# Kernel tuning notes

Hardware: AMD Instinct MI355X
Metric: run time of the kernel (lower is better)

## Reference

```python
"""Hybrid YOCO-style decoder trunk (causal).

Layers 0..N_A-1: dilated sliding-window attention (LongNet mixture of dilations) + ConvFFN.
After the last such layer one shared K/V is projected from the residual stream.
Layers N_A..DEPTH-1: differential attention (Diff-Transformer) reading the shared K/V + ConvFFN.
Every sub-layer uses sandwich RMSNorm; one T5 relative-position bias table is shared by all layers.
Input x: (BATCH, SEQ, D_MODEL) float32. Output: (BATCH, SEQ, D_MODEL).
"""
import math
import jax, jax.numpy as jnp
from jax import lax

D_MODEL = 1024
BATCH = 8
SEQ = 4096
DEPTH = 2

N_A_LAYERS = (DEPTH + 1) // 2
N_B_LAYERS = DEPTH - N_A_LAYERS
HEAD_DIM = 64
N_HEADS = D_MODEL // (2 * HEAD_DIM)
DIL_GROUPS = ((128, 1), (512, 4), (2048, 16))
N_GROUPS = len(DIL_GROUPS)
ATTN_BLOCK = 128
DIFF_V_DIM = 2 * HEAD_DIM
D_FF = ((8 * D_MODEL // 3 + 127) // 128) * 128
CONV_WIDTH = 3
NUM_BUCKETS = 32
MAX_DISTANCE = 2048
RMS_EPS = 1e-6
SUBLN_EPS = 1e-5


def rms_norm(x, g, eps=RMS_EPS):
    xf = x.astype(jnp.float32)
    y = xf * lax.rsqrt(jnp.mean(xf * xf, axis=-1, keepdims=True) + eps)
    return (y * g.astype(jnp.float32)).astype(x.dtype)


def rel_bias(table, dist):
    n = jnp.maximum(dist, 0)
    max_exact = NUM_BUCKETS // 2
    nf = jnp.maximum(n, 1).astype(jnp.float32)
    large = max_exact + (jnp.log(nf / max_exact) / math.log(MAX_DISTANCE / max_exact)
                         * (NUM_BUCKETS - max_exact)).astype(jnp.int32)
    large = jnp.minimum(large, NUM_BUCKETS - 1)
    bucket = jnp.where(n < max_exact, n, large)
    return jnp.take(table, bucket, axis=1).astype(jnp.float32)


def dilated_group_attention(q, k, v, table, window, dilation):
    b, s, h, dh = q.shape
    r = dilation
    n = s // r
    wu = window // dilation
    nb = -(-n // ATTN_BLOCK)
    n_p = nb * ATTN_BLOCK

    def to_blocks(t):
        t = t.reshape(b, n, r, h, dh)
        t = jnp.pad(t, ((0, 0), (0, n_p - n), (0, 0), (0, 0), (0, 0)))
        return t.reshape(b, nb, ATTN_BLOCK, r, h, dh)

    def with_prev(t):
        prev = jnp.pad(t, ((0, 0), (1, 0), (0, 0), (0, 0), (0, 0), (0, 0)))[:, :-1]
        return jnp.concatenate([prev, t], axis=2)

    qb = to_blocks(q)
    kc = with_prev(to_blocks(k))
    vc = with_prev(to_blocks(v))

    qi = jnp.arange(ATTN_BLOCK)[:, None]
    ki = jnp.arange(2 * ATTN_BLOCK)[None, :]
    dist_u = qi + ATTN_BLOCK - ki
    band = (dist_u >= 0) & (dist_u <= wu)
    has_prev = (jnp.arange(nb)[:, None, None] > 0) | (ki[None] >= ATTN_BLOCK)
    mask = band[None] & has_prev
    bias = rel_bias(table, dist_u * r)

    logits = jnp.einsum('bnqrhd,bnkrhd->bnrhqk', qb, kc,
                        preferred_element_type=jnp.float32) * (dh ** -0.5) + bias[None, None, None]
    logits = jnp.where(mask[None, :, None, None], logits, -jnp.inf)
    m = jnp.max(logits, axis=-1, keepdims=True)
    p = jnp.exp(logits - m)
    den = jnp.sum(p, axis=-1, keepdims=True)
    o = jnp.einsum('bnrhqk,bnkrhd->bnqrhd', p / den, vc.astype(jnp.float32))
    lse = (m + jnp.log(den))[..., 0]

    o = o.reshape(b, n_p, r, h, dh)[:, :n].reshape(b, s, h, dh)
    lse = lse.transpose(0, 1, 4, 2, 3).reshape(b, n_p, r, h)[:, :n].reshape(b, s, h)
    return o, lse


def dilated_mixer(x, w_in, w_out, table):
    b, s, _ = x.shape
    proj = (x @ w_in).reshape(b, s, N_GROUPS, 3, N_HEADS, HEAD_DIM)
    outs, lses = [], []
    for g, (window, dil) in enumerate(DIL_GROUPS):
        o, lse = dilated_group_attention(proj[:, :, g, 0], proj[:, :, g, 1], proj[:, :, g, 2],
                                         table, window, dil)
        outs.append(o)
        lses.append(lse)
    alpha = jax.nn.softmax(jnp.stack(lses, axis=-1), axis=-1)
    o = jnp.einsum('gbshd,bshg->bshd', jnp.stack(outs), alpha)
    return o.reshape(b, s, N_HEADS * HEAD_DIM).astype(x.dtype) @ w_out


def diff_mixer(x, k_sh, v_sh, w_q, lq1, lk1, lq2, lk2, subln_g, w_out, table, lambda_init):
    b, s, _ = x.shape
    q = (x @ w_q).reshape(b, s, N_HEADS, 2, HEAD_DIM)
    f32 = jnp.float32
    lam = (jnp.exp(jnp.sum(lq1.astype(f32) * lk1.astype(f32)))
           - jnp.exp(jnp.sum(lq2.astype(f32) * lk2.astype(f32))) + lambda_init)
    nq = s // ATTN_BLOCK
    qb = q.reshape(b, nq, ATTN_BLOCK, N_HEADS, 2, HEAD_DIM).transpose(1, 0, 2, 3, 4, 5)
    kpos = jnp.arange(s)
    scale = HEAD_DIM ** -0.5

    def block(args):
        i, qblk = args
        qpos = i * ATTN_BLOCK + jnp.arange(ATTN_BLOCK)
        dist = qpos[:, None] - kpos[None, :]
        bias = rel_bias(table, dist)
        logits = jnp.einsum('bqhcd,bkhcd->bhcqk', qblk, k_sh,
                            preferred_element_type=f32) * scale + bias[None, :, None]
        logits = jnp.where(dist >= 0, logits, -jnp.inf)
        p = jax.nn.softmax(logits, axis=-1)
        a = p[:, :, 0] - lam * p[:, :, 1]
        return jnp.einsum('bhqk,bkhe->bqhe', a, v_sh.astype(f32))

    o = lax.map(block, (jnp.arange(nq), qb))
    o = o.transpose(1, 0, 2, 3, 4).reshape(b, s, N_HEADS, DIFF_V_DIM)
    o = rms_norm(o, subln_g, SUBLN_EPS) * (1.0 - lambda_init)
    return o.reshape(b, s, N_HEADS * DIFF_V_DIM).astype(x.dtype) @ w_out


def conv_ffn(x, w_up, conv_w, conv_b, w_down):
    s = x.shape[1]
    u = x @ w_up
    up = jnp.pad(u, ((0, 0), (CONV_WIDTH - 1, 0), (0, 0)))
    c = conv_b
    for j in range(CONV_WIDTH):
        c = c + conv_w[j] * up[:, j:j + s]
    gate, val = jnp.split(c, 2, axis=-1)
    return (jax.nn.gelu(gate, approximate=False) * val) @ w_down


def setup_inputs(seed: int = 0) -> dict:
    key = jax.random.key(seed)
    ks = jax.random.split(key, 20)
    f32 = jnp.float32
    D = D_MODEL
    qkv_a = N_GROUPS * 3 * N_HEADS * HEAD_DIM
    a_width = N_HEADS * HEAD_DIM
    qk_b = N_HEADS * 2 * HEAD_DIM
    v_b = N_HEADS * DIFF_V_DIM
    nrm = lambda k, shp: jax.random.normal(k, shp, f32)
    return {
        'x': nrm(ks[0], (BATCH, SEQ, D)),
        'rel_bias_table': 0.2 * nrm(ks[1], (N_HEADS, NUM_BUCKETS)),
        'norm_g': 1.0 + 0.05 * nrm(ks[2], (DEPTH, 4, D)),
        'w_in_a': nrm(ks[3], (N_A_LAYERS, D, qkv_a)) * D ** -0.5,
        'w_out_a': nrm(ks[4], (N_A_LAYERS, a_width, D)) * a_width ** -0.5,
        'kv_norm_g': 1.0 + 0.05 * nrm(ks[5], (D,)),
        'w_k_shared': nrm(ks[6], (D, qk_b)) * D ** -0.5,
        'w_v_shared': nrm(ks[7], (D, v_b)) * D ** -0.5,
        'w_q_b': nrm(ks[8], (N_B_LAYERS, D, qk_b)) * D ** -0.5,
        'lam_q1': 0.1 * nrm(ks[9], (N_B_LAYERS, HEAD_DIM)),
        'lam_k1': 0.1 * nrm(ks[10], (N_B_LAYERS, HEAD_DIM)),
        'lam_q2': 0.1 * nrm(ks[11], (N_B_LAYERS, HEAD_DIM)),
        'lam_k2': 0.1 * nrm(ks[12], (N_B_LAYERS, HEAD_DIM)),
        'subln_g': 1.0 + 0.05 * nrm(ks[13], (N_B_LAYERS, DIFF_V_DIM)),
        'w_out_b': nrm(ks[14], (N_B_LAYERS, v_b, D)) * v_b ** -0.5,
        'w_up': nrm(ks[15], (DEPTH, D, 2 * D_FF)) * D ** -0.5,
        'conv_w': nrm(ks[16], (DEPTH, CONV_WIDTH, 2 * D_FF)) * CONV_WIDTH ** -0.5,
        'conv_b': 0.02 * nrm(ks[17], (DEPTH, 2 * D_FF)),
        'w_down': nrm(ks[18], (DEPTH, D_FF, D)) * D_FF ** -0.5,
    }


def reference(x, rel_bias_table, norm_g, w_in_a, w_out_a, kv_norm_g, w_k_shared, w_v_shared,
              w_q_b, lam_q1, lam_k1, lam_q2, lam_k2, subln_g, w_out_b, w_up, conv_w, conv_b,
              w_down):
    b, s, _ = x.shape
    h = x
    k_shared = None
    v_shared = None
    for layer in range(DEPTH):
        g = norm_g[layer]
        if layer < N_A_LAYERS:
            mix = dilated_mixer(rms_norm(h, g[0]), w_in_a[layer], w_out_a[layer], rel_bias_table)
        else:
            j = layer - N_A_LAYERS
            lambda_init = 0.8 - 0.6 * math.exp(-0.3 * layer)
            mix = diff_mixer(rms_norm(h, g[0]), k_shared, v_shared, w_q_b[j],
                             lam_q1[j], lam_k1[j], lam_q2[j], lam_k2[j], subln_g[j],
                             w_out_b[j], rel_bias_table, lambda_init)
        h = h + rms_norm(mix, g[1])
        ff = conv_ffn(rms_norm(h, g[2]), w_up[layer], conv_w[layer], conv_b[layer], w_down[layer])
        h = h + rms_norm(ff, g[3])
        if layer == N_A_LAYERS - 1:
            kv_src = rms_norm(h, kv_norm_g)
            k_shared = (kv_src @ w_k_shared).reshape(b, s, N_HEADS, 2, HEAD_DIM)
            v_shared = (kv_src @ w_v_shared).reshape(b, s, N_HEADS, DIFF_V_DIM)
    return h
```

## Files before the change

kernel.hip:

```cpp
#include <hip/hip_runtime.h>
#include <hip/hip_cooperative_groups.h>
#include <cstdio>
#include <cstdint>
namespace pg8 {
#define PG8_LAS __attribute__((address_space(3)))
typedef unsigned short bf16_t;
typedef short bf16x8 __attribute__((ext_vector_type(8)));
typedef float f32x4 __attribute__((ext_vector_type(4)));
typedef unsigned u32x4 __attribute__((ext_vector_type(4)));
constexpr int BM = 256, BK = 64, HALF = 128, HTB = HALF * BK * 2  , STAGE_BYTES = 8 * HTB, NXCD = 8, WGM = 8;

__host__ __device__ __forceinline__ int lds_byte(int r, int c) { const int st = (r >> 4) * 2 + (c >> 5), rr = r & 15, cc = c & 31, ob = rr * 64 + cc * 2; return st * 1024 + (ob ^ (((ob >> 9) & 1) << 5)); }
__host__ __device__ __forceinline__ void stage_rc(int b, int& R, int& C) { const int st = b / 1024, sb = b % 1024, swz = sb ^ (((sb >> 9) & 1) << 5); R = (st >> 1) * 16 + swz / 64; C = (st & 1) * 32 + (swz % 64) / 2; }
__host__ __device__ __forceinline__ int perm32(int rho) { const int n = rho >> 4, i = rho & 15; return 8 * (i >> 2) + 4 * n + (i & 3); }

struct Unit { int pm, pn; };
struct Gemm { const bf16_t* A; const bf16_t* Bt; int M, N, K; };

struct StaticOrder {
    int nM, nN, nwg, G, c;
    __host__ __device__ void init(int M, int N, int G_, int c_) { nM = M / BM; nN = N / BM; nwg = nM * nN; G = G_; c = c_; }
    __host__ __device__ bool next(int i, Unit& u) const {
        const long L = (long)i * G + c; if (L >= nwg) return false;
        int wgid = (int)L; { const int q = nwg / NXCD, r = nwg % NXCD, xcd = wgid % NXCD, off = wgid / NXCD; wgid = (xcd < r ? xcd * (q + 1) : r * (q + 1) + (xcd - r) * q) + off; }
// ... 205 lines not shown
#define LAUNDER_S(x) asm volatile("" : "+s"(x))
__device__ __forceinline__ unsigned f2bf(float f) { unsigned u = __builtin_bit_cast(unsigned, f); return (u + 0x7fffu + ((u >> 16) & 1u)) >> 16; }
__device__ __forceinline__ unsigned pk2(float lo, float hi) { return f2bf(lo) | (f2bf(hi) << 16); }
__device__ __forceinline__ float bflo(unsigned w) { return __uint_as_float(w << 16); }
__device__ __forceinline__ float bfhi(unsigned w) { return __uint_as_float(w & 0xffff0000u); }
__device__ __forceinline__ float wave_sum(float v) {
#pragma unroll
    for (int o = 1; o < 64; o <<= 1) v += __shfl_xor(v, o);
    return v;
}
__device__ __forceinline__ int t5_bucket(int n) {
    if (n < 16) return n;
    return 16 + (n >= 22) + (n >= 30) + (n >= 40) + (n >= 54) + (n >= 73) + (n >= 99) + (n >= 134) + (n >= 182) + (n >= 246) + (n >= 332) + (n >= 450) + (n >= 609) + (n >= 825) + (n >= 1117) + (n >= 1513);
}

#define PHASE_IDS \
    int tid_ = threadIdx.x; LAUNDER_V(tid_); const int lane = tid_ & 63, wave = __builtin_amdgcn_readfirstlane(tid_ >> 6); \
    const int G_ = gridDim.x, bx_ = blockIdx.x; const int vcu_ = (G_ % 8 == 0) ? (bx_ % 8) * (G_ / 8) + bx_ / 8 : bx_; \
    const int gw = vcu_ * NWAVES + wave, ngw = G_ * NWAVES, gtid = bx_ * NTHR + tid_, gstride = G_ * NTHR; \
    (void)lane; (void)wave; (void)gw; (void)ngw; (void)gtid; (void)gstride;

struct Args {
    const float* in[19]; float* out; unsigned char* ws; int ph_lo, ph_hi;
};

__device__ __forceinline__ void tr_item(const float* W, int K, int N, bf16* WT, int k0, int n0, int drow0, const float* gk, float cs, LAS float* scr, int lane) {
#pragma unroll 8
    for (int i = 0; i < 32; ++i) { const int kk = 2 * i + (lane >> 5); const float g = gk ? gk[k0 + kk] : 1.f;
        scr[kk * 33 + (lane & 31)] = W[(size_t)(k0 + kk) * N + n0 + (lane & 31)] * (g * cs); }
    LDS_WAIT(); asm volatile("" ::: "memory");
    const int c = lane & 7;
#pragma unroll
    for (int j = 0; j < 4; ++j) { const int n = (lane >> 3) + 8 * j; const LAS float* s = scr + (8 * c) * 33 + n;
        v4u o; o.x = pk2(s[0 * 33], s[1 * 33]); o.y = pk2(s[2 * 33], s[3 * 33]); o.z = pk2(s[4 * 33], s[5 * 33]); o.w = pk2(s[6 * 33], s[7 * 33]);
        *(v4u*)(WT + (size_t)(drow0 + n) * K + k0 + 8 * c) = o; }
    LDS_WAIT(); asm volatile("" ::: "memory");
}
__device__ __forceinline__ void tr_mat(int r, const float* W, int K, int N, bf16* WT, int rowoff, const float* gk, int kind, LAS float* scr, int lane) {
    const int nblk = N / 32, kb = r / nblk, nb = r % nblk, n0 = nb * 32; int dr = n0; float cs = 1.f;
    if (kind == 1) cs = ((n0 % 1536) < 512) ? C2 : 1.f;
    if (kind == 2) cs = C2;
    if (kind == 3) dr = (n0 < FF) ? 256 * (n0 / 128) + (n0 % 128) : 256 * ((n0 - FF) / 128) + 128 + ((n0 - FF) % 128);
    tr_item(W, K, N, WT, kb * 64, n0, dr + rowoff, gk, cs, scr, lane);
}

__device__ __forceinline__ void prologue(const Args& a, LAS unsigned char* lds) {
    PHASE_IDS
    LAS float* scr = (LAS float*)(lds + wave * 16384);
    unsigned char* ws = a.ws;
    const float* norm_g = a.in[2];
    constexpr int I_WIN = 16 * 144, I_WOA = 8 * 32, I_SQ = 16 * 32, I_UP = 16 * 176, I_DN = 44 * 32;
    constexpr int NITEMS = I_WIN + I_WOA + 4 * I_SQ + 2 * I_UP + 2 * I_DN;
    for (int it = gw; it < NITEMS; it += ngw) {
        int r = it;
        if (r < I_WIN) { tr_mat(r, a.in[3], DM, NQKVA, (bf16*)(ws + WS_WIN), 0, norm_g + 0 * DM, 1, scr, lane); continue; } r -= I_WIN;
        if (r < I_WOA) { tr_mat(r, a.in[4], AW, DM, (bf16*)(ws + WS_WOA), 0, nullptr, 0, scr, lane); continue; } r -= I_WOA;
        if (r < I_SQ) { tr_mat(r, a.in[6], DM, DM, (bf16*)(ws + WS_WKVQ), 0, a.in[5], 0, scr, lane); continue; } r -= I_SQ;
        if (r < I_SQ) { tr_mat(r, a.in[7], DM, DM, (bf16*)(ws + WS_WKVQ), 1024, a.in[5], 0, scr, lane); continue; } r -= I_SQ;
        if (r < I_SQ) { tr_mat(r, a.in[8], DM, DM, (bf16*)(ws + WS_WKVQ), 2048, norm_g + 4 * DM, 2, scr, lane); continue; } r -= I_SQ;
        if (r < I_SQ) { tr_mat(r, a.in[14], DM, DM, (bf16*)(ws + WS_WOB), 0, nullptr, 0, scr, lane); continue; } r -= I_SQ;
        if (r < I_UP) { tr_mat(r, a.in[15], DM, NUP, (bf16*)(ws + WS_WUP0), 0, norm_g + 2 * DM, 3, scr, lane); continue; } r -= I_UP;
        if (r < I_UP) { tr_mat(r, a.in[15] + (size_t)DM * NUP, DM, NUP, (bf16*)(ws + WS_WUP1), 0, norm_g + 6 * DM, 3, scr, lane); continue; } r -= I_UP;
        if (r < I_DN) { tr_mat(r, a.in[18], FF, DM, (bf16*)(ws + WS_WDN0), 0, nullptr, 0, scr, lane); continue; } r -= I_DN;
        tr_mat(r, a.in[18] + (size_t)FF * DM, FF, DM, (bf16*)(ws + WS_WDN1), 0, nullptr, 0, scr, lane);
    }
    { float* par = (float*)(ws + WS_PAR); const int gt0 = gw * 64 + lane, ngt0 = ngw * 64;
      for (int i = gt0; i < PAR_END; i += ngt0) { float v;
        if (i < PAR_CONVW) v = a.in[2][i]; else if (i < PAR_CONVB) v = a.in[16][i - PAR_CONVW]; else if (i < PAR_LAM) v = a.in[17][i - PAR_CONVB];
        else if (i < PAR_SUBG) { const int k = i - PAR_LAM; v = a.in[9 + (k >> 6)][k & 63]; } else v = a.in[13][i - PAR_SUBG];
        par[i] = v; } }
    const float* table = a.in[1];
    float* tabB = (float*)(ws + WS_TABB); float* tabA = (float*)(ws + WS_TABA);
    const int gt = gw * 64 + lane, ngt = ngw * 64;
    for (int i = gt; i < 8 * TABB_STRIDE; i += ngt) { const int h = i / TABB_STRIDE, d = i % TABB_STRIDE - 64; tabB[i] = d < 0 ? 0.f : table[h * 32 + t5_bucket(d)] * LOG2E; }
    for (int i = gt; i < 3 * 8 * 132; i += ngt) { const int g = i / (8 * 132), h = (i / 132) % 8, du = i % 132; const int r = 1 << (2 * g);
        tabA[i] = du <= 128 ? table[h * 32 + t5_bucket(du * r)] * LOG2E : 0.f; }
    const float* x = a.in[0]; bf16* XN = (bf16*)(ws + WS_XN);
    for (int m = gw; m < TOK; m += ngw) {
        const f32x4* xr = (const f32x4*)(x + (size_t)m * DM) + lane; f32x4 v[4]; float s = 0.f;
#pragma unroll
        for (int j = 0; j < 4; ++j) { v[j] = xr[64 * j]; s += (v[j].x * v[j].x + v[j].y * v[j].y) + (v[j].z * v[j].z + v[j].w * v[j].w); }
        const float rs = 1.f / sqrtf(wave_sum(s) * (1.f / DM) + RMS_EPS);
        v2u* o8 = (v2u*)(XN + (size_t)m * DM) + lane;
#pragma unroll
        for (int j = 0; j < 4; ++j) { v2u w; w.x = pk2(v[j].x * rs, v[j].y * rs); w.y = pk2(v[j].z * rs, v[j].w * rs); o8[64 * j] = w; }
    }
}

__device__ __forceinline__ void rowpass(const bf16* mix, const float* g, const float* hin, float* hout, bf16* xn) {
    PHASE_IDS
    for (int m = gw; m < TOK; m += ngw) {
        const v2u* mr = (const v2u*)(mix + (size_t)m * DM) + lane; f32x4 v[4]; float s = 0.f;
#pragma unroll
        for (int j = 0; j < 4; ++j) { const v2u w = mr[64 * j]; v[j] = (f32x4){bflo(w.x), bfhi(w.x), bflo(w.y), bfhi(w.y)};
            s += (v[j].x * v[j].x + v[j].y * v[j].y) + (v[j].z * v[j].z + v[j].w * v[j].w); }
        const float rs = 1.f / sqrtf(wave_sum(s) * (1.f / DM) + RMS_EPS);
        const f32x4* gr = (const f32x4*)g + lane; const f32x4* hr = (const f32x4*)(hin + (size_t)m * DM) + lane; f32x4* ho = (f32x4*)(hout + (size_t)m * DM) + lane;
        float s2 = 0.f;
#pragma unroll
        for (int j = 0; j < 4; ++j) { const f32x4 gv = gr[64 * j], hv = hr[64 * j]; v[j] = hv + v[j] * rs * gv; ho[64 * j] = v[j];
            s2 += (v[j].x * v[j].x + v[j].y * v[j].y) + (v[j].z * v[j].z + v[j].w * v[j].w); }
        if (xn) {
            const float rs2 = 1.f / sqrtf(wave_sum(s2) * (1.f / DM) + RMS_EPS);
            v2u* o8 = (v2u*)(xn + (size_t)m * DM) + lane;
#pragma unroll
            for (int j = 0; j < 4; ++j) { v2u w; w.x = pk2(v[j].x * rs2, v[j].y * rs2); w.y = pk2(v[j].z * rs2, v[j].w * rs2); o8[64 * j] = w; }
        }
    }
}

__device__ __forceinline__ void ld8(const bf16* p, float* f) { const v4u w = *(const v4u*)p; f[0] = bflo(w.x); f[1] = bfhi(w.x); f[2] = bflo(w.y); f[3] = bfhi(w.y); f[4] = bflo(w.z); f[5] = bfhi(w.z); f[6] = bflo(w.w); f[7] = bfhi(w.w); }

namespace da {
typedef short bf16x8 __attribute__((ext_vector_type(8)));
typedef short s16x4 __attribute__((ext_vector_type(4)));
typedef short v4i16_t __attribute__((ext_vector_type(4)));
typedef float f32x16 __attribute__((ext_vector_type(16)));
typedef float f32x2_t __attribute__((ext_vector_type(2))); typedef __bf16 bf16x2_t __attribute__((ext_vector_type(2)));
constexpr int KBUF = 0, VBUF = 32768, TABL = 65536, TABL_FLOATS = 128 + SEQ, XCH = 0;
__device__ __forceinline__ unsigned cvtpk(float lo, float hi) { f32x2_t v = {lo, hi}; bf16x2_t b = __builtin_convertvector(v, bf16x2_t); return __builtin_bit_cast(unsigned, b); }
__device__ __forceinline__ s16x4 vtr(const LAS unsigned char* p) { return __builtin_bit_cast(s16x4, __builtin_amdgcn_ds_read_tr16_b64_v4i16((LAS v4i16_t*)p)); }
__device__ __forceinline__ float swapmax(float v) { auto rr = __builtin_amdgcn_permlane32_swap(__float_as_uint(v), __float_as_uint(v), false, false); return fmaxf(__uint_as_float(rr[0]), __uint_as_float(rr[1])); }
__device__ __forceinline__ float swapsum(float v) { auto rr = __builtin_amdgcn_permlane32_swap(__float_as_uint(v), __float_as_uint(v), false, false); return __uint_as_float(rr[0]) + __uint_as_float(rr[1]); }
#define DA_CST0(r) (((r) & 3) + 8 * ((r) >> 2))

__device__ __forceinline__ void diff_unit(int b, int h, int qblk, const bf16* kvq, float lam, const float* subg, bf16* Ob, LAS unsigned char* lds, int wave, int lane) {
    const int r32 = lane & 31, hi = lane >> 5, qt = wave >> 1, c = wave & 1;
    const int q0 = qblk * 128 + qt * 32, NT = 2 * qblk + 2;
    const size_t rowb = (size_t)b * SEQ;
    const LAS float* tabL = (const LAS float*)(lds + TABL);
    bf16x8 qf[4];
    { const bf16* qp = kvq + (rowb + q0 + r32) * NKVQ + 2048 + h * 128 + c * 64 + hi * 8;
#pragma unroll
      for (int d0 = 0; d0 < 4; ++d0) qf[d0] = *(const bf16x8*)(qp + 16 * d0); }
    const bf16* ksrc = kvq + (rowb + lane) * NKVQ + h * 128 + wave * 8;
    const bf16* vsrc = kvq + (rowb + 16 * (wave & 3) + (lane >> 2)) * NKVQ + 1024 + h * 128 + (wave >> 2) * 32 + (lane & 3) * 8;
    const int sdst = wave * 1024 + lane * 16;
    const LAS unsigned char* vb0 = lds + VBUF + ((lane >> 4) & 1) * 32 + (lane & 3) * 8 + (4 * hi + ((lane & 15) >> 2)) * 64;
    f32x16 o[4];
#pragma unroll
    for (int i = 0; i < 4; ++i)
#pragma unroll
        for (int r = 0; r < 16; ++r) o[i][r] = 0.f;
    float m = -INFINITY, l = 0.f;
    v4u kr0, kr1, vr0, vr1;
    kr0 = *(const v4u*)ksrc; kr1 = *(const v4u*)(ksrc + 64); vr0 = *(const v4u*)vsrc; vr1 = *(const v4u*)(vsrc + 64);
    *(LAS v4u*)(lds + KBUF + sdst) = kr0; *(LAS v4u*)(lds + KBUF + 8192 + sdst) = kr1; *(LAS v4u*)(lds + VBUF + sdst) = vr0; *(LAS v4u*)(lds + VBUF + 8192 + sdst) = vr1;
    __syncthreads();
#pragma unroll 1
    for (int kt = 0; kt < NT; ++kt) {
        const int buf = kt & 1; const bool more = kt + 1 < NT;
        if (more) { const size_t off = (size_t)(kt + 1) * 64 * NKVQ; kr0 = *(const v4u*)(ksrc + off); kr1 = *(const v4u*)(ksrc + off + 64); vr0 = *(const v4u*)(vsrc + off); vr1 = *(const v4u*)(vsrc + off + 64); }
        if (64 * kt <= q0 + 31) {
            f32x16 p0, p1;
#pragma unroll
            for (int r = 0; r < 16; ++r) { p0[r] = 0.f; p1[r] = 0.f; }
            const LAS unsigned char* kb = lds + KBUF + buf * 16384 + (8 * c + hi) * 1024 + r32 * 16;
#pragma unroll
            for (int d0 = 0; d0 < 4; ++d0) { const bf16x8 a0 = *(const LAS bf16x8*)(kb + d0 * 2048), a1 = *(const LAS bf16x8*)(kb + d0 * 2048 + 512);
                p0 = __builtin_amdgcn_mfma_f32_32x32x16_bf16(a0, qf[d0], p0, 0, 0, 0); p1 = __builtin_amdgcn_mfma_f32_32x32x16_bf16(a1, qf[d0], p1, 0, 0, 0); }
            const int idx0 = q0 + r32 - 64 * kt - 4 * hi;
            const LAS float* tb = tabL + (128 - 59) + idx0;
#pragma unroll
            for (int r = 0; r < 16; ++r) { p0[r] += tb[59 - DA_CST0(r)]; p1[r] += tb[27 - DA_CST0(r)]; }
            if (64 * kt + 63 > q0) {
#pragma unroll
                for (int r = 0; r < 16; ++r) { if (DA_CST0(r) > idx0) p0[r] = -INFINITY; if (32 + DA_CST0(r) > idx0) p1[r] = -INFINITY; }
            }
            float rm = fmaxf(p0[0], p1[0]);
#pragma unroll
            for (int r = 1; r < 16; ++r) rm = fmaxf(rm, fmaxf(p0[r], p1[r]));
            rm = swapmax(rm);
            const float mn = fmaxf(m, rm); const float al = __builtin_amdgcn_exp2f(m - mn); m = mn;
            float ls = 0.f;
#pragma unroll
            for (int r = 0; r < 16; ++r) { p0[r] = __builtin_amdgcn_exp2f(p0[r] - mn); p1[r] = __builtin_amdgcn_exp2f(p1[r] - mn); ls += p0[r] + p1[r]; }
            l = l * al + ls;
#pragma unroll
            for (int i = 0; i < 4; ++i)
#pragma unroll
                for (int r = 0; r < 16; ++r) o[i][r] *= al;
            v4u pw[4];
#pragma unroll
            for (int x = 0; x < 4; ++x) { pw[0][x] = cvtpk(p0[2 * x], p0[2 * x + 1]); pw[1][x] = cvtpk(p0[8 + 2 * x], p0[9 + 2 * x]); pw[2][x] = cvtpk(p1[2 * x], p1[2 * x + 1]); pw[3][x] = cvtpk(p1[8 + 2 * x], p1[9 + 2 * x]); }
            const LAS unsigned char* vb = vb0 + buf * 16384;
#pragma unroll
            for (int db = 0; db < 4; ++db)
#pragma unroll
                for (int ks = 0; ks < 4; ++ks) { const s16x4 lo = vtr(vb + db * 4096 + ks * 1024), hh = vtr(vb + db * 4096 + ks * 1024 + 512);
                    const bf16x8 vf = (bf16x8){lo[0], lo[1], lo[2], lo[3], hh[0], hh[1], hh[2], hh[3]};
                    o[db] = __builtin_amdgcn_mfma_f32_32x32x16_bf16(vf, __builtin_bit_cast(bf16x8, pw[ks]), o[db], 0, 0, 0); }
        }
        if (more) { const int nb = (buf ^ 1) * 16384; *(LAS v4u*)(lds + KBUF + nb + sdst) = kr0; *(LAS v4u*)(lds + KBUF + nb + 8192 + sdst) = kr1; *(LAS v4u*)(lds + VBUF + nb + sdst) = vr0; *(LAS v4u*)(lds + VBUF + nb + 8192 + sdst) = vr1; }
        __syncthreads();
    }
    const float il = 1.f / swapsum(l);
    LAS float* xch = (LAS float*)(lds + XCH) + (qt * 64) * 64 + lane;
    if (c == 1) {
#pragma unroll
        for (int i = 0; i < 4; ++i)
#pragma unroll
            for (int r = 0; r < 16; ++r) xch[(i * 16 + r) * 64] = o[i][r] * il;
    }
    __syncthreads();
    if (c == 0) {
        float ss = 0.f;
#pragma unroll
        for (int i = 0; i < 4; ++i)
#pragma unroll
            for (int r = 0; r < 16; ++r) { const float v = o[i][r] * il - lam * xch[(i * 16 + r) * 64]; o[i][r] = v; ss += v * v; }
        ss = swapsum(ss);
        const float rs = 1.f / sqrtf(ss * (1.f / 128.f) + SUBLN_EPS) * (1.f - LAMBDA_INIT);
        bf16* op = Ob + (rowb + q0 + r32) * DM + h * 128 + 4 * hi;
#pragma unroll
        for (int i = 0; i < 4; ++i)
#pragma unroll
            for (int rr = 0; rr < 4; ++rr) { const f32x4 sg = *(const f32x4*)(subg + 32 * i + 8 * rr + 4 * hi);
                v2u w; w.x = cvtpk(o[i][4 * rr] * rs * sg.x, o[i][4 * rr + 1] * rs * sg.y); w.y = cvtpk(o[i][4 * rr + 2] * rs * sg.z, o[i][4 * rr + 3] * rs * sg.w);
                *(v2u*)(op + 32 * i + 8 * rr) = w; }
    }
    __syncthreads();
}
}

__device__ __forceinline__ void diff_attn_phase(const bf16* kvq, const float* tabB, const float* par, bf16* Ob, LAS unsigned char* lds) {
    PHASE_IDS
    float lam;
    { const float* lp = par + PAR_LAM; const float p1 = lp[lane] * lp[64 + lane], p2 = lp[128 + lane] * lp[192 + lane]; lam = expf(wave_sum(p1)) - expf(wave_sum(p2)) + LAMBDA_INIT; }
    const float* subg = par + PAR_SUBG;
    const int bh = vcu_ >> 2, j = vcu_ & 3, b = bh >> 3, h = bh & 7;
    { LAS float* tabL = (LAS float*)(lds + da::TABL); const float* src = tabB + h * TABB_STRIDE;
      for (int i = tid_; i < da::TABL_FLOATS; i += NTHR) tabL[i] = i < 64 ? 0.f : src[i - 64]; }
    __syncthreads();
#pragma unroll 1
    for (int u = 0; u < 8; ++u) {
        const int base = 4 * (u >> 1) + j; const int qblk = (u & 1) ? 31 - base : base;
        da::diff_unit(b, h, qblk, kvq, lam, subg, Ob, lds, wave, lane);
    }
}

namespace dl {
using da::bf16x8; using da::s16x4; using da::f32x16; using da::cvtpk; using da::vtr; using da::swapmax; using da::swapsum;
constexpr int STAGE = 0, TAB = 32768;
__device__ __forceinline__ void task(int b, int h, int tb, int g, int ti, const bf16* qkv, bf16* Og, float* LSE, LAS unsigned char* lds, int wave, int lane) {
    const int r32 = lane & 31, hi = lane >> 5;
    const int sh = 2 * g;
    int c, m0;
    if (g == 0) { c = 0; m0 = tb * 512 + 32 * ti; } else if (g == 1) { c = ti & 3; m0 = tb * 128 + 32 * (ti >> 2); } else { c = ti; m0 = tb * 32; }
    const size_t rowb = (size_t)b * SEQ;
    const int gcol = g * 1536 + h * 64;
    const int qtok = ((m0 + r32) << sh) + c;
    bf16x8 qf[4];
    { const bf16* qp = qkv + (rowb + qtok) * NQKVA + gcol + hi * 8;
#pragma unroll
      for (int d0 = 0; d0 < 4; ++d0) qf[d0] = *(const bf16x8*)(qp + 16 * d0); }
    const int jmin = (m0 >= 128) ? 0 : 4 - (m0 >> 5);
    f32x16 o[2];
#pragma unroll
    for (int i = 0; i < 2; ++i)
#pragma unroll
        for (int r = 0; r < 16; ++r) o[i][r] = 0.f;
    float m = -INFINITY, l = 0.f;
    LAS unsigned char* stg = lds + STAGE + wave * 4096;
    const LAS unsigned char* vb = stg + ((lane >> 4) & 1) * 32 + (lane & 3) * 8 + (4 * hi + ((lane & 15) >> 2)) * 64;
    const LAS float* tab = (const LAS float*)(lds + TAB) + g * 132;
    const bf16* kbase = qkv + rowb * NQKVA + gcol + 512 + hi * 8;
    const bf16* vbase = qkv + rowb * NQKVA + gcol + 1024 + (lane & 3) * 8;
    bf16x8 kn[4]; v4u vn[4];
#define DL_LOAD(j) do { const int ku0_ = m0 - 128 + 32 * (j); const bf16* kp_ = kbase + (size_t)(((ku0_ + r32) << sh) + c) * NQKVA; \
        _Pragma("unroll") for (int d0 = 0; d0 < 4; ++d0) kn[d0] = *(const bf16x8*)(kp_ + 16 * d0); \
        _Pragma("unroll") for (int i = 0; i < 4; ++i) vn[i] = *(const v4u*)(vbase + (size_t)(((ku0_ + 16 * (i & 1) + (lane >> 2)) << sh) + c) * NQKVA + 32 * (i >> 1)); } while (0)
    DL_LOAD(jmin);
#pragma unroll 1
    for (int j = jmin; j <= 4; ++j) {
        bf16x8 kf[4]; v4u vv[4];
#pragma unroll
        for (int i = 0; i < 4; ++i) { kf[i] = kn[i]; vv[i] = vn[i]; }
        if (j < 4) DL_LOAD(j + 1);
        f32x16 p;
#pragma unroll
        for (int r = 0; r < 16; ++r) p[r] = 0.f;
#pragma unroll
        for (int d0 = 0; d0 < 4; ++d0) p = __builtin_amdgcn_mfma_f32_32x32x16_bf16(kf[d0], qf[d0], p, 0, 0, 0);
        const int du0 = 128 - 32 * j + r32 - 4 * hi;
        const LAS float* tb = tab + du0 - 27;
#pragma unroll
        for (int r = 0; r < 16; ++r) p[r] += tb[27 - DA_CST0(r)];
        if (j == 0 || j == 4) {
#pragma unroll
            for (int r = 0; r < 16; ++r) { const int du = du0 - DA_CST0(r); if (du < 0 || du > 128) p[r] = -INFINITY; }
        }
        float rm = p[0];
#pragma unroll
        for (int r = 1; r < 16; ++r) rm = fmaxf(rm, p[r]);
        rm = swapmax(rm);
        const float mn = fmaxf(m, rm); const float al = __builtin_amdgcn_exp2f(m - mn); m = mn;
        float ls = 0.f;
#pragma unroll
        for (int r = 0; r < 16; ++r) { p[r] = __builtin_amdgcn_exp2f(p[r] - mn); ls += p[r]; }
        l = l * al + ls;
#pragma unroll
        for (int i = 0; i < 2; ++i)
#pragma unroll
            for (int r = 0; r < 16; ++r) o[i][r] *= al;
        v4u pw[2];
#pragma unroll
        for (int x = 0; x < 4; ++x) { pw[0][x] = cvtpk(p[2 * x], p[2 * x + 1]); pw[1][x] = cvtpk(p[8 + 2 * x], p[9 + 2 * x]); }
#pragma unroll
        for (int i = 0; i < 4; ++i) *(LAS v4u*)(stg + i * 1024 + lane * 16) = vv[i];
#pragma unroll
        for (int db = 0; db < 2; ++db)
#pragma unroll
            for (int ks = 0; ks < 2; ++ks) { const s16x4 lo = vtr(vb + (db * 2 + ks) * 1024), hh = vtr(vb + (db * 2 + ks) * 1024 + 512);
                const bf16x8 vf = (bf16x8){lo[0], lo[1], lo[2], lo[3], hh[0], hh[1], hh[2], hh[3]};
                o[db] = __builtin_amdgcn_mfma_f32_32x32x16_bf16(vf, __builtin_bit_cast(bf16x8, pw[ks]), o[db], 0, 0, 0); }
    }
#undef DL_LOAD
    const float lt = swapsum(l); const float il = 1.f / lt;
    bf16* op = Og + ((size_t)g * TOK + rowb + qtok) * AW + h * 64 + 4 * hi;
#pragma unroll
    for (int i = 0; i < 2; ++i)
#pragma unroll
        for (int rr = 0; rr < 4; ++rr) { v2u w; w.x = cvtpk(o[i][4 * rr] * il, o[i][4 * rr + 1] * il); w.y = cvtpk(o[i][4 * rr + 2] * il, o[i][4 * rr + 3] * il); *(v2u*)(op + 32 * i + 8 * rr) = w; }
    if (hi == 0) LSE[((size_t)g * TOK + rowb + qtok) * 8 + h] = m + __builtin_amdgcn_logf(lt);
}
}

__device__ __forceinline__ void dilated_attn_phase(const bf16* qkv, const float* tabA, bf16* Og, float* LSE, bf16* Oa, LAS unsigned char* lds) {
    PHASE_IDS
#pragma unroll 1
    for (int unit = vcu_; unit < 512; unit += G_) {
        const int b = unit >> 6, h = (unit >> 3) & 7, tb = unit & 7;
        { LAS float* tl = (LAS float*)(lds + dl::TAB); for (int i = tid_; i < 3 * 132; i += NTHR) tl[i] = tabA[((i / 132) * 8 + h) * 132 + (i % 132)]; }
        __syncthreads();
#pragma unroll 1
        for (int i = 0; i < 6; ++i) { const int t = wave + 8 * i; dl::task(b, h, tb, t >> 4, t & 15, qkv, Og, LSE, lds, wave, lane); }
        __threadfence(); __syncthreads(); __threadfence();
        const size_t tok0 = (size_t)b * SEQ + tb * 512;
#pragma unroll 1
        for (int it = tid_; it < 4096; it += NTHR) { const int tk = it >> 3, ch = it & 7; const size_t tok = tok0 + tk;
            const float l0 = LSE[tok * 8 + h], l1 = LSE[((size_t)TOK + tok) * 8 + h], l2 = LSE[((size_t)2 * TOK + tok) * 8 + h];
            const float mx = fmaxf(l0, fmaxf(l1, l2)); float a0 = __builtin_amdgcn_exp2f(l0 - mx), a1 = __builtin_amdgcn_exp2f(l1 - mx), a2 = __builtin_amdgcn_exp2f(l2 - mx);
            const float inv = 1.f / (a0 + a1 + a2); a0 *= inv; a1 *= inv; a2 *= inv;
            float f0[8], f1[8], f2[8]; ld8(Og + tok * AW + h * 64 + ch * 8, f0); ld8(Og + ((size_t)TOK + tok) * AW + h * 64 + ch * 8, f1); ld8(Og + ((size_t)2 * TOK + tok) * AW + h * 64 + ch * 8, f2);
            float r8[8];
#pragma unroll
            for (int e = 0; e < 8; ++e) r8[e] = a0 * f0[e] + a1 * f1[e] + a2 * f2[e];
            v4u w; w.x = pk2(r8[0], r8[1]); w.y = pk2(r8[2], r8[3]); w.z = pk2(r8[4], r8[5]); w.w = pk2(r8[6], r8[7]);
            *(v4u*)(Oa + tok * AW + h * 64 + ch * 8) = w; }
        __syncthreads();
    }
}

__device__ __forceinline__ float dpp_ror1(float v) { return __builtin_bit_cast(float, __builtin_amdgcn_update_dpp(0, __builtin_bit_cast(int, v), 0x121, 0xf, 0xf, false)); }
__device__ __forceinline__ float dpp_ror2(float v) { return __builtin_bit_cast(float, __builtin_amdgcn_update_dpp(0, __builtin_bit_cast(int, v), 0x122, 0xf, 0xf, false)); }
struct EpiConvGate {
    static constexpr bool PERM = true, AFTER_DRAIN = false, AMAP = true;
    bf16* gated; float* part; float* last; const float* cw; const float* cb;
    __device__ __forceinline__ void operator()(const pg8::f32x4 (&acc)[2][2][4][2], const pg8::Unit& u, int wr, int wc, int fr, int fq) const {
        typedef pg8::f32x4 f4;
        const int blk = u.pm * 2 + wr; const size_t row0 = (size_t)blk * 128;
        const bool is15 = fr == 15, ge14 = fr >= 14;
#pragma unroll
        for (int n = 0; n < 2; ++n) {
            const int j0 = u.pn * 128 + wc * 32 + 8 * fq + 4 * n;
            f4 w[2][3], bb[2];
#pragma unroll
            for (int bj = 0; bj < 2; ++bj) { bb[bj] = *(const f4*)(cb + bj * FF + j0);
#pragma unroll
                for (int jj = 0; jj < 3; ++jj) w[bj][jj] = *(const f4*)(cw + jj * NUP + bj * FF + j0); }
            f4 pv[2] = {(f4){0.f, 0.f, 0.f, 0.f}, (f4){0.f, 0.f, 0.f, 0.f}};
#pragma unroll
            for (int ai = 0; ai < 2; ++ai)
#pragma unroll
                for (int m = 0; m < 4; ++m) {
                    f4 c[2];
#pragma unroll
                    for (int bj = 0; bj < 2; ++bj) { const f4 cur = acc[ai][bj][m][n]; f4 s1, s2;
#pragma unroll
                        for (int e = 0; e < 4; ++e) { s1[e] = dpp_ror1(is15 ? pv[bj][e] : cur[e]); s2[e] = dpp_ror2(ge14 ? pv[bj][e] : cur[e]); }
                        c[bj] = bb[bj] + w[bj][2] * cur + w[bj][1] * s1 + w[bj][0] * s2; pv[bj] = cur; }
                    if (ai == 0 && m == 0 && fr < 2) {
#pragma unroll
                        for (int bj = 0; bj < 2; ++bj) *(f4*)(part + ((size_t)blk * 2 + fr) * NUP + bj * FF + j0) = c[bj];
                    } else {
                        const pg8::f32x2 ga = pg8::gelu_pk((pg8::f32x2){c[0][0], c[0][1]}), gb = pg8::gelu_pk((pg8::f32x2){c[0][2], c[0][3]});
                        v2u o; o.x = pg8::cvt_pk_bf16(ga.x * c[1][0], ga.y * c[1][1]); o.y = pg8::cvt_pk_bf16(gb.x * c[1][2], gb.y * c[1][3]);
                        *(v2u*)(gated + (row0 + 64 * ai + 16 * m + fr) * FF + j0) = o;
                    }
                    if (ai == 1 && m == 3 && ge14) {
#pragma unroll
                        for (int bj = 0; bj < 2; ++bj) *(f4*)(last + ((size_t)blk * 2 + (fr - 14)) * NUP + bj * FF + j0) = acc[1][bj][3][n];
                    }
                }
        }
    }
};
__device__ __forceinline__ void conv_fixup(const float* part, const float* last, const float* cw, bf16* gated) {
    PHASE_IDS
    for (int it = gtid; it < 256 * 2 * 352; it += gstride) {
        const int j = (it % 352) * 8, rho = (it / 352) & 1, blk = it / 704;
        float cg[8], cv[8];
        { const float* pp = part + ((size_t)blk * 2 + rho) * NUP + j;
#pragma unroll
          for (int e = 0; e < 8; ++e) { cg[e] = pp[e]; cv[e] = pp[FF + e]; } }
        if (blk & 31) {
            const float* l0 = last + ((size_t)(blk - 1) * 2) * NUP + j; const float* l1 = l0 + NUP;
#pragma unroll
            for (int e = 0; e < 8; ++e) {
                if (rho == 0) { cg[e] += cw[NUP + j + e] * l1[e] + cw[j + e] * l0[e]; cv[e] += cw[NUP + FF + j + e] * l1[FF + e] + cw[FF + j + e] * l0[FF + e]; }
                else { cg[e] += cw[j + e] * l1[e]; cv[e] += cw[FF + j + e] * l1[FF + e]; } }
        }
        float r[8];
#pragma unroll
        for (int e = 0; e < 8; e += 2) { const pg8::f32x2 g2 = pg8::gelu_pk((pg8::f32x2){cg[e], cg[e + 1]}); r[e] = g2.x * cv[e]; r[e + 1] = g2.y * cv[e + 1]; }
        v4u w; w.x = pk2(r[0], r[1]); w.y = pk2(r[2], r[3]); w.z = pk2(r[4], r[5]); w.w = pk2(r[6], r[7]);
        *(v4u*)(gated + ((size_t)blk * 128 + rho) * FF + j) = w;
    }
}

#define XB_TMO      128
#define XB_XCNT(j)  (256  + 64 * (j))
#define XB_XSUB(j)  (1280 + 64 * (j))
#define XB_XGEN(j)  (2304 + 64 * (j))
#define XB_TOP      3328
#define XB_TOPGEN   3392
#define XCD_BAR_WORDS 3456
#define XB_SPIN_CAP (1u << 18)

__device__ __forceinline__ unsigned xb_ld(unsigned* p)              { return __hip_atomic_load(p, __ATOMIC_RELAXED, __HIP_MEMORY_SCOPE_AGENT); }
__device__ __forceinline__ unsigned xb_add(unsigned* p, unsigned v) { return __hip_atomic_fetch_add(p, v, __ATOMIC_RELAXED, __HIP_MEMORY_SCOPE_AGENT); }
__device__ __forceinline__ unsigned xb_xcc_id() { return (unsigned)__builtin_amdgcn_s_getreg((3 << 11) | 20) & 0xFu; }
#define XB_SPIN(cond, bar) do { unsigned _sp = 0; while (cond) { __builtin_amdgcn_s_sleep(1); \
    if ((++_sp & 255u) == 0u) { if (xb_ld(&(bar)[XB_TMO])) break; if (_sp > XB_SPIN_CAP) { atomicAdd(&(bar)[XB_TMO], 1u); break; } } } } while (0)

struct XcdBarrier {
    unsigned* bar; unsigned x;
    volatile LAS unsigned* st;
};

__device__ __forceinline__ XcdBarrier xcd_barrier_post(unsigned* bar, volatile LAS unsigned* st) {
    XcdBarrier b; b.bar = bar; b.x = xb_xcc_id(); b.st = st;
    if (threadIdx.x == 0) (void)xb_add(&bar[XB_XCNT(b.x)], 1u);
    return b;
}
__device__ __forceinline__ void xcd_barrier_complete(unsigned* bar, unsigned x, unsigned& nloc, unsigned& nx) {
    const unsigned G = gridDim.x * gridDim.y * gridDim.z;
    unsigned sum, cnt, mine, sp = 0u;
    for (;;) {
        sum = 0u; cnt = 0u; mine = 0u;
#pragma unroll
        for (unsigned j = 0; j < 16; ++j) { const unsigned c = xb_ld(&bar[XB_XCNT(j)]); sum += c; cnt += (c > 0u) ? 1u : 0u; mine = (j == x) ? c : mine; }
        if (sum == G) break;
        __builtin_amdgcn_s_sleep(1);
        if ((++sp & 255u) == 0u) { if (xb_ld(&bar[XB_TMO])) break; if (sp > XB_SPIN_CAP) { atomicAdd(&bar[XB_TMO], 1u); break; } }
    }
    nloc = mine > 0u ? mine : 1u; nx = cnt > 0u ? cnt : 1u;
}

__device__ __forceinline__ void xcd_barrier(const XcdBarrier& b) {
    asm volatile("s_waitcnt vmcnt(0)" ::: "memory");
    __syncthreads();
    if (threadIdx.x == 0) {
        unsigned* bar = b.bar;
        __builtin_amdgcn_s_waitcnt(0);
        unsigned nloc = b.st[0], nx = b.st[1];
        if (nloc == 0u) { xcd_barrier_complete(bar, b.x, nloc, nx); b.st[0] = nloc; b.st[1] = nx; }
        const unsigned old = xb_add(&bar[XB_XSUB(b.x)], 1u);
        const unsigned gen = old / nloc;
        if (old + 1u == (gen + 1u) * nloc) {
            __builtin_amdgcn_fence(__ATOMIC_RELEASE, "agent");
            asm volatile("s_waitcnt vmcnt(0)" ::: "memory");
            const unsigned og = xb_add(&bar[XB_TOP], 1u);
            const unsigned tg = og / nx;
            if (og + 1u == (tg + 1u) * nx) xb_add(&bar[XB_TOPGEN], 1u);
            else XB_SPIN(xb_ld(&bar[XB_TOPGEN]) == tg, bar);
            __builtin_amdgcn_fence(__ATOMIC_ACQUIRE, "agent");
            xb_add(&bar[XB_XGEN(b.x)], 1u);
            asm volatile("s_waitcnt vmcnt(0)" ::: "memory");
        } else {
            XB_SPIN(xb_ld(&bar[XB_XGEN(b.x)]) == gen, bar);
            __builtin_amdgcn_fence(__ATOMIC_ACQUIRE, "agent");
            asm volatile("s_waitcnt vmcnt(0)" ::: "memory");
        }
    }
    __syncthreads();
}

namespace cg = cooperative_groups;
#define GEMM_PHASE(A_, B_, M_, N_, K_, O_, LDC_) do { pg8::Gemm g{(const bf16*)(A_), (const bf16*)(B_), M_, N_, K_}; pg8::StaticOrder S; S.init(M_, N_, (int)gridDim.x, (int)blockIdx.x); \
// ... 57 lines not shown
```

Baseline: 3.875 ms.

## Software-pipeline LDS reads with MFMAs and add lazy rescaling in diff attention

In the differential-attention inner loop, K fragments are preloaded and V transposed reads are interleaved with the QK and PV MFMAs using sched_barriers, so LDS latency overlaps matrix work. The bias table is folded into the accumulator's initial value, removing a separate add pass. Online-softmax rescaling of O and l is now done only when the running max rises by more than 8 (log2 domain), skipping most rescale multiplies at the cost of larger unnormalized intermediates. The dilated phase also drops two __threadfence calls around a __syncthreads, relying on the block barrier alone for visibility of the global LSE and Og writes within the workgroup.

```diff
diff --git a/kernel.hip b/kernel.hip
--- a/kernel.hip
+++ b/kernel.hip
@@ -381,17 +381,27 @@
         const int buf = kt & 1; const bool more = kt + 1 < NT;
         if (more) { const size_t off = (size_t)(kt + 1) * 64 * NKVQ; kr0 = *(const v4u*)(ksrc + off); kr1 = *(const v4u*)(ksrc + off + 64); vr0 = *(const v4u*)(vsrc + off); vr1 = *(const v4u*)(vsrc + off + 64); }
         if (64 * kt <= q0 + 31) {
-            f32x16 p0, p1;
-#pragma unroll
-            for (int r = 0; r < 16; ++r) { p0[r] = 0.f; p1[r] = 0.f; }
-            const LAS unsigned char* kb = lds + KBUF + buf * 16384 + (8 * c + hi) * 1024 + r32 * 16;
-#pragma unroll
-            for (int d0 = 0; d0 < 4; ++d0) { const bf16x8 a0 = *(const LAS bf16x8*)(kb + d0 * 2048), a1 = *(const LAS bf16x8*)(kb + d0 * 2048 + 512);
-                p0 = __builtin_amdgcn_mfma_f32_32x32x16_bf16(a0, qf[d0], p0, 0, 0, 0); p1 = __builtin_amdgcn_mfma_f32_32x32x16_bf16(a1, qf[d0], p1, 0, 0, 0); }
             const int idx0 = q0 + r32 - 64 * kt - 4 * hi;
             const LAS float* tb = tabL + (128 - 59) + idx0;
-#pragma unroll
-            for (int r = 0; r < 16; ++r) { p0[r] += tb[59 - DA_CST0(r)]; p1[r] += tb[27 - DA_CST0(r)]; }
+            f32x16 p0, p1;
+#pragma unroll
+            for (int r = 0; r < 16; ++r) { p0[r] = tb[59 - DA_CST0(r)]; p1[r] = tb[27 - DA_CST0(r)]; }
+            const LAS unsigned char* kb = lds + KBUF + buf * 16384 + (8 * c + hi) * 1024 + r32 * 16;
+            bf16x8 ka[8];
+#pragma unroll
+            for (int d0 = 0; d0 < 4; ++d0) { ka[2 * d0] = *(const LAS bf16x8*)(kb + d0 * 2048); ka[2 * d0 + 1] = *(const LAS bf16x8*)(kb + d0 * 2048 + 512); }
+            const LAS unsigned char* vb = vb0 + buf * 16384;
+            s16x4 va[8], vc[8];
+#define DA_VREAD(dst, db) do { _Pragma("unroll") for (int ks = 0; ks < 4; ++ks) { dst[2 * ks] = vtr(vb + (db) * 4096 + ks * 1024); dst[2 * ks + 1] = vtr(vb + (db) * 4096 + ks * 1024 + 512); } } while (0)
+#define DA_PV(src, db) do { _Pragma("unroll") for (int ks = 0; ks < 4; ++ks) { const bf16x8 vf = (bf16x8){src[2 * ks][0], src[2 * ks][1], src[2 * ks][2], src[2 * ks][3], src[2 * ks + 1][0], src[2 * ks + 1][1], src[2 * ks + 1][2], src[2 * ks + 1][3]}; \
+                o[db] = __builtin_amdgcn_mfma_f32_32x32x16_bf16(vf, __builtin_bit_cast(bf16x8, pw[ks]), o[db], 0, 0, 0); } } while (0)
+#define DA_SB() __builtin_amdgcn_sched_barrier(0)
+            DA_VREAD(va, 0);
+            DA_SB();
+#pragma unroll
+            for (int d0 = 0; d0 < 4; ++d0) { p0 = __builtin_amdgcn_mfma_f32_32x32x16_bf16(ka[2 * d0], qf[d0], p0, 0, 0, 0); p1 = __builtin_amdgcn_mfma_f32_32x32x16_bf16(ka[2 * d0 + 1], qf[d0], p1, 0, 0, 0); }
+            DA_VREAD(vc, 1);
+            DA_SB();
             if (64 * kt + 63 > q0) {
 #pragma unroll
                 for (int r = 0; r < 16; ++r) { if (DA_CST0(r) > idx0) p0[r] = -INFINITY; if (32 + DA_CST0(r) > idx0) p1[r] = -INFINITY; }
@@ -400,25 +410,28 @@
 #pragma unroll
             for (int r = 1; r < 16; ++r) rm = fmaxf(rm, fmaxf(p0[r], p1[r]));
             rm = swapmax(rm);
-            const float mn = fmaxf(m, rm); const float al = __builtin_amdgcn_exp2f(m - mn); m = mn;
+            if (__any(rm > m + 8.f)) {
+                const float mn = fmaxf(m, rm); const float al = __builtin_amdgcn_exp2f(m - mn); m = mn; l *= al;
+#pragma unroll
+                for (int i = 0; i < 4; ++i)
+#pragma unroll
+                    for (int r = 0; r < 16; ++r) o[i][r] *= al;
+            }
             float ls = 0.f;
 #pragma unroll
-            for (int r = 0; r < 16; ++r) { p0[r] = __builtin_amdgcn_exp2f(p0[r] - mn); p1[r] = __builtin_amdgcn_exp2f(p1[r] - mn); ls += p0[r] + p1[r]; }
-            l = l * al + ls;
-#pragma unroll
-            for (int i = 0; i < 4; ++i)
-#pragma unroll
-                for (int r = 0; r < 16; ++r) o[i][r] *= al;
+            for (int r = 0; r < 16; ++r) { p0[r] = __builtin_amdgcn_exp2f(p0[r] - m); p1[r] = __builtin_amdgcn_exp2f(p1[r] - m); ls += p0[r] + p1[r]; }
+            l += ls;
             v4u pw[4];
 #pragma unroll
             for (int x = 0; x < 4; ++x) { pw[0][x] = cvtpk(p0[2 * x], p0[2 * x + 1]); pw[1][x] = cvtpk(p0[8 + 2 * x], p0[9 + 2 * x]); pw[2][x] = cvtpk(p1[2 * x], p1[2 * x + 1]); pw[3][x] = cvtpk(p1[8 + 2 * x], p1[9 + 2 * x]); }
-            const LAS unsigned char* vb = vb0 + buf * 16384;
-#pragma unroll
-            for (int db = 0; db < 4; ++db)
-#pragma unroll
-                for (int ks = 0; ks < 4; ++ks) { const s16x4 lo = vtr(vb + db * 4096 + ks * 1024), hh = vtr(vb + db * 4096 + ks * 1024 + 512);
-                    const bf16x8 vf = (bf16x8){lo[0], lo[1], lo[2], lo[3], hh[0], hh[1], hh[2], hh[3]};
-                    o[db] = __builtin_amdgcn_mfma_f32_32x32x16_bf16(vf, __builtin_bit_cast(bf16x8, pw[ks]), o[db], 0, 0, 0); }
+            DA_SB();
+            DA_PV(va, 0); DA_VREAD(va, 2); DA_SB();
+            DA_PV(vc, 1); DA_VREAD(vc, 3); DA_SB();
+            DA_PV(va, 2); DA_SB();
+            DA_PV(vc, 3);
+#undef DA_VREAD
+#undef DA_PV
+#undef DA_SB
         }
         if (more) { const int nb = (buf ^ 1) * 16384; *(LAS v4u*)(lds + KBUF + nb + sdst) = kr0; *(LAS v4u*)(lds + KBUF + nb + 8192 + sdst) = kr1; *(LAS v4u*)(lds + VBUF + nb + sdst) = vr0; *(LAS v4u*)(lds + VBUF + nb + 8192 + sdst) = vr1; }
         __syncthreads();
@@ -564,7 +577,7 @@
         __syncthreads();
 #pragma unroll 1
         for (int i = 0; i < 6; ++i) { const int t = wave + 8 * i; dl::task(b, h, tb, t >> 4, t & 15, qkv, Og, LSE, lds, wave, lane); }
-        __threadfence(); __syncthreads(); __threadfence();
+        __syncthreads();
         const size_t tok0 = (size_t)b * SEQ + tb * 512;
 #pragma unroll 1
         for (int it = tid_; it < 4096; it += NTHR) { const int tk = it >> 3, ch = it & 7; const size_t tok = tok0 + tk;
```

After: 3.317 ms. 14.4% less time.
